# Kernel optimization log

Hardware: AMD Instinct MI355X
Metric: run time of the kernel (lower is better)

The kernel has to match this reference:

```python
"""Two layers of a bidirectional hybrid encoder trunk with parallel head groups.

Each layer: adaLN modulation of a parameter-free LayerNorm of the stream by a
per-sequence conditioning vector c; ONE combined input projection whose columns
are partitioned into
  group A (chunked spatial-gating MLP, gMLP style, 8 channel groups x 128),
  group B (2-D neighbourhood attention over the 64-wide token grid, 16 heads x 64),
each with its own SiLU gate path (Mamba-style widening); the gated group outputs
are concatenated and passed through ONE output projection; then DeepNorm
post-LayerNorm: x <- LN(alpha * x + (1 + gate_c) * y).

Inputs:  x (BATCH, SEQ, D_MODEL), c (BATCH, D_MODEL), per-layer weights stacked on a
leading DEPTH axis.  Output: (BATCH, SEQ, D_MODEL).
"""
import jax, jax.numpy as jnp
from jax import lax
import numpy as np

D_MODEL = 2048
BATCH = 2
SEQ = 8192
DEPTH = 2

D_MIX = D_MODEL
D_SGU = D_MIX // 2
D_NA = D_MIX - D_SGU
SGU_CHUNK = 128
SGU_GROUP = 128
SGU_GROUPS = D_SGU // SGU_GROUP
NA_HEAD_DIM = 64
NA_HEADS = D_NA // NA_HEAD_DIM
GRID_W = 64
NA_KH_MAX = 8
NA_KW = 16
NA_QC = 16
NA_KC = NA_QC + NA_KW
IN_SPLITS = (D_SGU, 2 * D_SGU, 3 * D_SGU, 3 * D_SGU + D_NA, 3 * D_SGU + 2 * D_NA, 3 * D_SGU + 3 * D_NA)
D_IN = 3 * D_SGU + 4 * D_NA
DEEPNORM_ALPHA = (2 * DEPTH) ** 0.25
DEEPNORM_BETA = (8 * DEPTH) ** -0.25
ADA_SCALE = 0.1
LN_EPS = 1e-5


def _layernorm(x, g=None, b=None):
    xf = x.astype(jnp.float32)
    mu = jnp.mean(xf, axis=-1, keepdims=True)
    var = jnp.mean(jnp.square(xf - mu), axis=-1, keepdims=True)
    y = (xf - mu) * lax.rsqrt(var + LN_EPS)
    if g is not None:
        y = y * g.astype(jnp.float32) + b.astype(jnp.float32)
    return y.astype(x.dtype)


def _spatial_gating(u, v, z, norm_g, norm_b, w_s, b_s):
    """u * (W_s LN(v) + b) * silu(z), W_s mixing the 128 positions of each chunk, per channel group."""
    B, T, _ = u.shape
    n_chunks = T // SGU_CHUNK
    vg = v.reshape(B, T, SGU_GROUPS, SGU_GROUP)
    vg = _layernorm(vg, norm_g.reshape(SGU_GROUPS, SGU_GROUP), norm_b.reshape(SGU_GROUPS, SGU_GROUP))
    vc = vg.reshape(B, n_chunks, SGU_CHUNK, SGU_GROUPS, SGU_GROUP)
    sv = jnp.einsum('gpq,bnqgc->bnpgc', w_s, vc) + b_s.T[None, None, :, :, None]
    return u * sv.reshape(B, T, D_SGU) * jax.nn.silu(z)


def _na_tables(rows):
    """Static index tables for the clamped 2-D neighbourhood (numpy, from static shapes)."""
    kh = min(NA_KH_MAX, rows)
    r = np.arange(rows)
    row_start = np.clip(r - kh // 2, 0, rows - kh)
    row_bias_idx = row_start[:, None] + np.arange(kh)[None, :] - r[:, None] + NA_KH_MAX - 1
    ncb = GRID_W // NA_QC
    qc0 = np.arange(ncb) * NA_QC
    band_start = np.clip(qc0 - NA_KW // 2, 0, GRID_W - NA_KC)
    band_cols = band_start[:, None] + np.arange(NA_KC)[None, :]
    q_cols = qc0[:, None] + np.arange(NA_QC)[None, :]
    win_start = np.clip(q_cols - NA_KW // 2, 0, GRID_W - NA_KW)
    col_valid = ((band_cols[:, None, :] >= win_start[:, :, None])
                 & (band_cols[:, None, :] < win_start[:, :, None] + NA_KW))
    col_bias_idx = np.clip(band_cols[:, None, :] - q_cols[:, :, None] + NA_KW - 1, 0, 2 * NA_KW - 2)
    return (kh, row_start.astype(np.int32), row_bias_idx.astype(np.int32),
            band_cols.astype(np.int32), col_valid, col_bias_idx.astype(np.int32))


def _neighbourhood_attention(q, k, v, rpb):
    """q, k, v: (B, T, H, dh); each query attends to its clamped kh x NA_KW grid window."""
    B, T, H, dh = q.shape
    rows = T // GRID_W
    kh, row_start, row_bias_idx, band_cols, col_valid, col_bias_idx = _na_tables(rows)
    ncb = GRID_W // NA_QC
    to_grid = lambda a: a.reshape(B, rows, GRID_W, H, dh).transpose(0, 3, 1, 2, 4)
    kg, vg = to_grid(k), to_grid(v)
    q_rows = to_grid(q).reshape(B, H, rows, ncb, NA_QC, dh).transpose(2, 0, 1, 3, 4, 5)
    valid = jnp.asarray(col_valid)[None, None, :, :, None, :]
    col_bias_idx = jnp.asarray(col_bias_idx)[:, :, None, :]
    band_cols = jnp.asarray(band_cols)
    scale = dh ** -0.5

    def one_row(args):
        q_r, rs, rbi = args
        k_r = lax.dynamic_slice_in_dim(kg, rs, kh, axis=2)
        v_r = lax.dynamic_slice_in_dim(vg, rs, kh, axis=2)
        k_b = jnp.take(k_r, band_cols, axis=3)
        v_b = jnp.take(v_r, band_cols, axis=3)
        s = jnp.einsum('bhcqd,bhicxd->bhcqix', q_r, k_b).astype(jnp.float32) * scale
        bias = rpb[:, rbi[None, None, :, None], col_bias_idx]
        s = jnp.where(valid, s + bias[None].astype(jnp.float32), -1e30)
        p = jax.nn.softmax(s.reshape(B, H, ncb, NA_QC, kh * NA_KC), axis=-1)
        p = p.reshape(s.shape).astype(v.dtype)
        return jnp.einsum('bhcqix,bhicxd->bhcqd', p, v_b)

    out = lax.map(one_row, (q_rows, jnp.asarray(row_start), jnp.asarray(row_bias_idx)))
    out = out.reshape(rows, B, H, GRID_W, dh).transpose(1, 0, 3, 2, 4)
    return out.reshape(B, T, H * dh)


def setup_inputs(seed: int = 0) -> dict:
    key = jax.random.key(seed)
    ks = jax.random.split(key, 14)
    f32 = jnp.float32
    n = lambda k, s: jax.random.normal(k, s, f32)
    return {
        "x": n(ks[0], (BATCH, SEQ, D_MODEL)),
        "c": n(ks[1], (BATCH, D_MODEL)),
        "w_ada": n(ks[2], (DEPTH, D_MODEL, 3 * D_MODEL)) * (D_MODEL ** -0.5) * ADA_SCALE,
        "b_ada": n(ks[3], (DEPTH, 3 * D_MODEL)) * 0.01,
        "w_in": n(ks[4], (DEPTH, D_MODEL, D_IN)) * (D_MODEL ** -0.5),
        "sgu_norm_g": 1.0 + 0.02 * n(ks[5], (DEPTH, D_SGU)),
        "sgu_norm_b": 0.02 * n(ks[6], (DEPTH, D_SGU)),
        "w_spatial": n(ks[7], (DEPTH, SGU_GROUPS, SGU_CHUNK, SGU_CHUNK)) * (SGU_CHUNK ** -0.5),
        "b_spatial": 1.0 + 0.02 * n(ks[8], (DEPTH, SGU_GROUPS, SGU_CHUNK)),
        "rpb": 0.1 * n(ks[9], (DEPTH, NA_HEADS, 2 * NA_KH_MAX - 1, 2 * NA_KW - 1)),
        "w_out": n(ks[10], (DEPTH, D_MIX, D_MODEL)) * (D_MIX ** -0.5) * DEEPNORM_BETA,
        "ln_g": 1.0 + 0.02 * n(ks[11], (DEPTH, D_MODEL)),
        "ln_b": 0.02 * n(ks[12], (DEPTH, D_MODEL)),
    }


def reference(x, c, w_ada, b_ada, w_in, sgu_norm_g, sgu_norm_b, w_spatial, b_spatial, rpb, w_out, ln_g, ln_b):
    B, T, _ = x.shape
    for l in range(DEPTH):
        mod = jax.nn.silu(c) @ w_ada[l] + b_ada[l]
        shift, scale, gate = jnp.split(mod[:, None, :], 3, axis=-1)
        h = _layernorm(x) * (1.0 + scale) + shift
        proj = h @ w_in[l]
        u, v, z_a, q, k, v_b, z_b = jnp.split(proj, IN_SPLITS, axis=-1)
        y_a = _spatial_gating(jax.nn.gelu(u, approximate=False), jax.nn.gelu(v, approximate=False), z_a,
                              sgu_norm_g[l], sgu_norm_b[l], w_spatial[l], b_spatial[l])
        hs = (B, T, NA_HEADS, NA_HEAD_DIM)
        y_b = _neighbourhood_attention(q.reshape(hs), k.reshape(hs), v_b.reshape(hs), rpb[l]) * jax.nn.silu(z_b)
        y = jnp.concatenate([y_a, y_b], axis=-1) @ w_out[l]
        x = _layernorm(DEEPNORM_ALPHA * x + (1.0 + gate) * y, ln_g[l], ln_b[l])
    return x
```

## Files before the change

kernel.hip:

```cpp
#include <hip/hip_runtime.h>
#include <cstdio>
#include <cstdint>

#ifndef MK_N_LAUNCHES
#define MK_N_LAUNCHES 1
#endif

#define LAS __attribute__((address_space(3)))
#define GAS __attribute__((address_space(1)))
typedef unsigned short bf16_t;
typedef short bf16x8 __attribute__((ext_vector_type(8)));
typedef float f32x4 __attribute__((ext_vector_type(4)));
typedef float f32x2 __attribute__((ext_vector_type(2)));
typedef unsigned u32x4 __attribute__((ext_vector_type(4)));
typedef unsigned u32x2 __attribute__((ext_vector_type(2)));

constexpr int BATCH = 2, T = 8192, D = 2048, M = BATCH * T, DIN = 7168, DS = 1024, NG = 8, NH = 16, DEPTH = 2;
constexpr int NMOD = 3 * D;
constexpr float LN_EPS = 1e-5f;
constexpr float DN_ALPHA = 1.4142135623730951f;

typedef __bf16 bf16v2 __attribute__((ext_vector_type(2)));
__device__ __forceinline__ unsigned cvt_pk_bf16(float lo, float hi) { const f32x2 v = {lo, hi}; const bf16v2 r = __builtin_convertvector(v, bf16v2); return __builtin_bit_cast(unsigned, r); }
__device__ __forceinline__ float bf_lo(unsigned w) { return __builtin_bit_cast(float, w << 16); }
// ... 283 lines not shown
            xb_add(&bar[XB_XGEN(b.x)], 1u);
            asm volatile("s_waitcnt vmcnt(0)" ::: "memory");
        } else {
            XB_SPIN(xb_ld(&bar[XB_XGEN(b.x)]) == gen, bar);
            __builtin_amdgcn_fence(__ATOMIC_ACQUIRE, "agent");
            asm volatile("s_waitcnt vmcnt(0)" ::: "memory");
        }
    }
    __syncthreads();
}

struct Frame {
    LAS unsigned char* lds;
    int tid, lane, wave, vcu, G;
};

#define DPP_ADD(v, ctrl) ((v) + __builtin_bit_cast(float, __builtin_amdgcn_update_dpp(0, __builtin_bit_cast(int, (v)), (ctrl), 0xf, 0xf, true)))
__device__ __forceinline__ float wave_sum(float v) {
    v = DPP_ADD(v, 0xB1);
    v = DPP_ADD(v, 0x4E);
    v = DPP_ADD(v, 0x141);
    v = DPP_ADD(v, 0x140);
    const int vi = __builtin_bit_cast(int, v);
    const float r0 = __builtin_bit_cast(float, __builtin_amdgcn_readlane(vi, 0)), r1 = __builtin_bit_cast(float, __builtin_amdgcn_readlane(vi, 16));
    const float r2 = __builtin_bit_cast(float, __builtin_amdgcn_readlane(vi, 32)), r3 = __builtin_bit_cast(float, __builtin_amdgcn_readlane(vi, 48));
    return (r0 + r1) + (r2 + r3);
}

__device__ __forceinline__ void p0_transpose_item(const float* W, int N, bf16_t* WT, int K, int k0, int n0, int drow0, LAS float* scr, int lane) {
#pragma unroll 8
    for (int i = 0; i < 32; ++i) { const int kk = 2 * i + (lane >> 5); scr[kk * 33 + (lane & 31)] = __builtin_nontemporal_load(W + (size_t)(k0 + kk) * N + n0 + (lane & 31)); }
    LDS_WAIT(); asm volatile("" ::: "memory");
    const int c = lane & 7;
#pragma unroll
    for (int j = 0; j < 4; ++j) { const int n = (lane >> 3) + 8 * j; const LAS float* s = scr + (8 * c) * 33 + n;
        u32x4 o; o.x = cvt_pk_bf16(s[0 * 33], s[1 * 33]); o.y = cvt_pk_bf16(s[2 * 33], s[3 * 33]); o.z = cvt_pk_bf16(s[4 * 33], s[5 * 33]); o.w = cvt_pk_bf16(s[6 * 33], s[7 * 33]);
        *(u32x4*)(WT + (size_t)(drow0 + n) * K + k0 + 8 * c) = o; }
    LDS_WAIT(); asm volatile("" ::: "memory");
}
__device__ __forceinline__ int win_dest_row(int n0) {
    const int s = n0 >> 10, ch = n0 & 1023;
    switch (s) {
        case 0: return 256 * (ch >> 7) + (ch & 127);
        case 1: return 5120 + ch;
        case 2: return 256 * (ch >> 7) + 128 + (ch & 127);
        case 3: return 2048 + ch;
        case 4: return 3072 + ch;
        case 5: return 6144 + ch;
        default: return 4096 + ch;
    }
}
__device__ __forceinline__ void p0_weights(const Frame& F, const float* w_in, const float* w_out, bf16_t* WIN, bf16_t* WOUT, int l, int gw, int NGW) {
    LAS float* scr = (LAS float*)(F.lds + F.wave * 16384);
    constexpr int I_IN = (D / 64) * (DIN / 32), I_OUT = (D / 64) * (D / 32), I_L = I_IN + I_OUT;
    for (int it = gw; it < I_L; it += NGW) {
        int r = it;
        if (r < I_IN) { const int kb = r / (DIN / 32), nb = r % (DIN / 32);
            p0_transpose_item(w_in + (size_t)l * D * DIN, DIN, WIN + (size_t)l * DIN * D, D, 64 * kb, 32 * nb, win_dest_row(32 * nb), scr, F.lane); }
        else { r -= I_IN; const int kb = r / (D / 32), nb = r % (D / 32);
            p0_transpose_item(w_out + (size_t)l * D * D, D, WOUT + (size_t)l * D * D, D, 64 * kb, 32 * nb, 32 * nb, scr, F.lane); }
    }
}
__device__ __forceinline__ void p0_prologue(const Frame& F, const float* c_in, const float* w_ada, const float* b_ada, const float* w_in, const float* w_out, const float* w_sp,
                                            float* MOD, bf16_t* WIN, bf16_t* WOUT, bf16_t* WSB) {
    LAS float* sc = (LAS float*)F.lds;
    LAS float* red = (LAS float*)(F.lds + 16384);
    constexpr int NCH = 48, NIT = NMOD / NCH;
    for (int it = F.vcu; it < DEPTH * NIT; it += F.G) {
        for (int i = F.tid; i < BATCH * D; i += 512) sc[i] = silu_f(c_in[i]);
        __syncthreads();
        const int l = it / NIT, n0 = (it % NIT) * NCH;
        const int ln = F.lane < NCH ? F.lane : NCH - 1;
        const float* W = w_ada + (size_t)l * D * NMOD + n0 + ln;
        const int k0 = F.wave * 256;
        float a0 = 0.f, a1 = 0.f;
#pragma unroll 16
        for (int k = 0; k < 256; ++k) { const float w = __builtin_nontemporal_load(W + (size_t)(k0 + k) * NMOD); a0 += sc[k0 + k] * w; a1 += sc[D + k0 + k] * w; }
        red[(F.wave * 2 + 0) * 64 + F.lane] = a0; red[(F.wave * 2 + 1) * 64 + F.lane] = a1;
        __syncthreads();
        if (F.tid < 128 && (F.tid & 63) < NCH) { const int b = F.tid >> 6, lc = F.tid & 63; float s = 0.f;
#pragma unroll
            for (int w = 0; w < 8; ++w) s += red[(w * 2 + b) * 64 + lc];
            MOD[(size_t)(l * BATCH + b) * NMOD + n0 + lc] = s + b_ada[(size_t)l * NMOD + n0 + lc]; }
        __syncthreads();
    }
    p0_weights(F, w_in, w_out, WIN, WOUT, 0, F.vcu * 8 + F.wave, F.G * 8);
    const int gw = F.vcu * 8 + F.wave, NGW = F.G * 8;
    for (int i = (gw * 64 + F.lane) * 4; i < DEPTH * NG * 128 * 128; i += NGW * 64 * 4) { const f32x4 v = *(const f32x4*)(w_sp + i); u32x2 o; o.x = cvt_pk_bf16(v[0], v[1]); o.y = cvt_pk_bf16(v[2], v[3]); *(u32x2*)(WSB + i) = o; }
}

struct LnStage { const bf16_t* y; const float* g; const float* b; };
__device__ __forceinline__ void ln_row_norm(f32x4 (&v)[8], float& rstd) {
    float s = 0.f;
#pragma unroll
    for (int j = 0; j < 8; ++j) s += (v[j][0] + v[j][1]) + (v[j][2] + v[j][3]);
    const float mean = wave_sum(s) * (1.f / D); float s2 = 0.f;
#pragma unroll
    for (int j = 0; j < 8; ++j) { v[j] = v[j] - mean; s2 += (v[j][0] * v[j][0] + v[j][1] * v[j][1]) + (v[j][2] * v[j][2] + v[j][3] * v[j][3]); }
    rstd = __builtin_amdgcn_rsqf(wave_sum(s2) * (1.f / D) + LN_EPS);
}
__device__ __forceinline__ void ln_phase(const Frame& F, const float* src, const LnStage sa, const LnStage sb, float* xout, bool has_h, const float* modn, bf16_t* H) {
    LAS float* tga = (LAS float*)F.lds;
    LAS float* tba = tga + D; LAS float* tgb = tba + D; LAS float* tbb = tgb + D; LAS float* ts = tbb + D; LAS float* th = ts + D;
    for (int rb = F.vcu; rb < M / 64; rb += F.G) {
        const int bat = (rb * 64) / T;
        __syncthreads();
        for (int i = F.tid; i < D; i += 512) {
            if (sa.y) { tga[i] = sa.g[i]; tba[i] = sa.b[i]; }
            if (sb.y) { tgb[i] = sb.g[i]; tbb[i] = sb.b[i]; }
            if (has_h) { th[i] = modn[(size_t)bat * NMOD + i]; ts[i] = 1.0f + modn[(size_t)bat * NMOD + D + i]; }
        }
        __syncthreads();
        for (int i = 0; i < 8; ++i) {
            const size_t row = (size_t)rb * 64 + F.wave * 8 + i;
            const f32x4* xr = (const f32x4*)(src + row * D) + F.lane;
            f32x4 v[8]; u32x2 ya[8], yb[8];
#pragma unroll
            for (int j = 0; j < 8; ++j) v[j] = __builtin_nontemporal_load(xr + 64 * j);
            if (sa.y) { const u32x2* yr = (const u32x2*)(sa.y + row * D) + F.lane;
#pragma unroll
                for (int j = 0; j < 8; ++j) ya[j] = yr[64 * j]; }
            if (sb.y) { const u32x2* yr = (const u32x2*)(sb.y + row * D) + F.lane;
#pragma unroll
                for (int j = 0; j < 8; ++j) yb[j] = yr[64 * j]; }
            if (sa.y) {
#pragma unroll
                for (int j = 0; j < 8; ++j) v[j] = v[j] * DN_ALPHA + (f32x4){bf_lo(ya[j].x), bf_hi(ya[j].x), bf_lo(ya[j].y), bf_hi(ya[j].y)};
                float rstd; ln_row_norm(v, rstd);
#pragma unroll
                for (int j = 0; j < 8; ++j) v[j] = v[j] * rstd * *(const LAS f32x4*)(tga + 4 * F.lane + 256 * j) + *(const LAS f32x4*)(tba + 4 * F.lane + 256 * j);
            }
            if (sb.y) {
#pragma unroll
                for (int j = 0; j < 8; ++j) v[j] = v[j] * DN_ALPHA + (f32x4){bf_lo(yb[j].x), bf_hi(yb[j].x), bf_lo(yb[j].y), bf_hi(yb[j].y)};
                float rstd; ln_row_norm(v, rstd);
#pragma unroll
                for (int j = 0; j < 8; ++j) v[j] = v[j] * rstd * *(const LAS f32x4*)(tgb + 4 * F.lane + 256 * j) + *(const LAS f32x4*)(tbb + 4 * F.lane + 256 * j);
            }
            if (xout) { f32x4* xo = (f32x4*)(xout + row * D) + F.lane;
#pragma unroll
                for (int j = 0; j < 8; ++j) __builtin_nontemporal_store(v[j], xo + 64 * j); }
            if (has_h) {
                float rstd; ln_row_norm(v, rstd);
                u32x2* ho = (u32x2*)(H + row * D) + F.lane;
#pragma unroll
                for (int j = 0; j < 8; ++j) { const f32x4 o = v[j] * rstd * *(const LAS f32x4*)(ts + 4 * F.lane + 256 * j) + *(const LAS f32x4*)(th + 4 * F.lane + 256 * j);
                    u32x2 w; w.x = cvt_pk_bf16(o[0], o[1]); w.y = cvt_pk_bf16(o[2], o[3]); ho[64 * j] = w; }
            }
        }
    }
    __syncthreads();
}

__device__ __forceinline__ void lds_sync() { asm volatile("s_waitcnt lgkmcnt(0)" ::: "memory"); __builtin_amdgcn_s_barrier(); asm volatile("" ::: "memory"); }
constexpr int SG_LDP = 136;
constexpr int SG_W_OFF = 0, SG_VT_OFF = 34816, SG_GY_OFF = 69632, SG_RED_OFF = 104448, SG_STAT_OFF = SG_RED_OFF + 8192;
__device__ __forceinline__ void sgu_phase(const Frame& F, int l, const float* sgu_g, const float* sgu_b, const float* b_sp, const bf16_t* WSB, const bf16_t* VGT, const bf16_t* GA, bf16_t* YC) {
    LAS bf16_t* wl = (LAS bf16_t*)(F.lds + SG_W_OFF);
    LAS bf16_t* vt = (LAS bf16_t*)(F.lds + SG_VT_OFF);
    LAS bf16_t* gy = (LAS bf16_t*)(F.lds + SG_GY_OFF);
    LAS float* red = (LAS float*)(F.lds + SG_RED_OFF);
    LAS float* stat = (LAS float*)(F.lds + SG_STAT_OFF);
    const int fr = F.lane & 15, fq = F.lane >> 4;
    const int chunk = F.tid & 15, rq = F.tid >> 4;
    const int hG = F.G / 2, hf = F.vcu / hG, vl = F.vcu % hG, nitems = NG * (T / 128);
    const int per = (nitems + hG - 1) / hG;
    u32x4 vw[4], gv[4];
    float gam[4], bet[4], bsv[8];
    { const int sc = min(vl * per, nitems - 1), g = sc / (T / 128), bn = hf * (T / 128) + sc % (T / 128);
#pragma unroll
      for (int j = 0; j < 4; ++j) { vw[j] = *(const u32x4*)(VGT + ((size_t)bn * DS + g * 128 + rq + 32 * j) * 128 + 8 * chunk); gv[j] = *(const u32x4*)(GA + ((size_t)bn * 128 + rq + 32 * j) * DS + g * 128 + 8 * chunk); } }
    for (int ii = 0; ii < per;) {
      const int s_run = vl * per + ii; if (s_run >= nitems) break;
      const int g = s_run / (T / 128);
      lds_sync();
      {
            const bf16_t* Wg = WSB + ((size_t)l * NG + g) * 128 * 128;
            u32x4 wv[4];
#pragma unroll
            for (int j = 0; j < 4; ++j) wv[j] = *(const u32x4*)(Wg + (rq + 32 * j) * 128 + 8 * chunk);
#pragma unroll
            for (int j = 0; j < 4; ++j) { gam[j] = sgu_g[(size_t)l * DS + g * 128 + rq + 32 * j]; bet[j] = sgu_b[(size_t)l * DS + g * 128 + rq + 32 * j]; }
#pragma unroll
            for (int nt = 0; nt < 8; ++nt) bsv[nt] = b_sp[((size_t)l * NG + g) * 128 + 16 * nt + fr];
#pragma unroll
            for (int j = 0; j < 4; ++j) *(LAS u32x4*)(wl + (rq + 32 * j) * SG_LDP + 8 * chunk) = wv[j];
      }
      for (bool first = true; ii < per; ++ii, first = false) {
        const int s = vl * per + ii; if (s >= nitems || s / (T / 128) != g) break;
        const int bn = hf * (T / 128) + s % (T / 128);
        const size_t m0 = (size_t)bn * 128;
        if (!first) lds_sync();
#pragma unroll
        for (int j = 0; j < 4; ++j) *(LAS u32x4*)(gy + (rq + 32 * j) * SG_LDP + 8 * chunk) = gv[j];
        float x[4][8], s1[8], s2[8];
#pragma unroll
        for (int j = 0; j < 4; ++j) { x[j][0] = bf_lo(vw[j].x); x[j][1] = bf_hi(vw[j].x); x[j][2] = bf_lo(vw[j].y); x[j][3] = bf_hi(vw[j].y); x[j][4] = bf_lo(vw[j].z); x[j][5] = bf_hi(vw[j].z); x[j][6] = bf_lo(vw[j].w); x[j][7] = bf_hi(vw[j].w); }
        { const int sn = (ii + 1 < per && s + 1 < nitems) ? s + 1 : s, gn = sn / (T / 128), bnn = hf * (T / 128) + sn % (T / 128);
#pragma unroll
          for (int j = 0; j < 4; ++j) { vw[j] = *(const u32x4*)(VGT + ((size_t)bnn * DS + gn * 128 + rq + 32 * j) * 128 + 8 * chunk); gv[j] = *(const u32x4*)(GA + ((size_t)bnn * 128 + rq + 32 * j) * DS + gn * 128 + 8 * chunk); } }
#pragma unroll
        for (int e = 0; e < 8; ++e) { s1[e] = (x[0][e] + x[1][e]) + (x[2][e] + x[3][e]); s2[e] = (x[0][e] * x[0][e] + x[1][e] * x[1][e]) + (x[2][e] * x[2][e] + x[3][e] * x[3][e]);
            s1[e] += __shfl_xor(s1[e], 16); s1[e] += __shfl_xor(s1[e], 32); s2[e] += __shfl_xor(s2[e], 16); s2[e] += __shfl_xor(s2[e], 32); }
        if (fq == 0) {
            *(LAS f32x4*)(red + (F.wave * 2 + 0) * 128 + 8 * chunk) = (f32x4){s1[0], s1[1], s1[2], s1[3]}; *(LAS f32x4*)(red + (F.wave * 2 + 0) * 128 + 8 * chunk + 4) = (f32x4){s1[4], s1[5], s1[6], s1[7]};
            *(LAS f32x4*)(red + (F.wave * 2 + 1) * 128 + 8 * chunk) = (f32x4){s2[0], s2[1], s2[2], s2[3]}; *(LAS f32x4*)(red + (F.wave * 2 + 1) * 128 + 8 * chunk + 4) = (f32x4){s2[4], s2[5], s2[6], s2[7]};
        }
        lds_sync();
        if (F.tid < 128) { float a1 = 0.f, a2 = 0.f;
#pragma unroll
            for (int w = 0; w < 8; ++w) { a1 += red[(w * 2 + 0) * 128 + F.tid]; a2 += red[(w * 2 + 1) * 128 + F.tid]; }
            const float mean = a1 * (1.f / 128.f); const float var = fmaxf(a2 * (1.f / 128.f) - mean * mean, 0.f);
            stat[2 * F.tid] = mean; stat[2 * F.tid + 1] = __builtin_amdgcn_rsqf(var + LN_EPS); }
        lds_sync();
        {
            float mu[8], rs[8];
#pragma unroll
            for (int e = 0; e < 8; e += 2) { const f32x4 st4 = *(const LAS f32x4*)(stat + 2 * (8 * chunk + e)); mu[e] = st4[0]; rs[e] = st4[1]; mu[e + 1] = st4[2]; rs[e + 1] = st4[3]; }
#pragma unroll
            for (int j = 0; j < 4; ++j) { u32x4 o;
                o.x = cvt_pk_bf16((x[j][0] - mu[0]) * rs[0] * gam[j] + bet[j], (x[j][1] - mu[1]) * rs[1] * gam[j] + bet[j]);
                o.y = cvt_pk_bf16((x[j][2] - mu[2]) * rs[2] * gam[j] + bet[j], (x[j][3] - mu[3]) * rs[3] * gam[j] + bet[j]);
                o.z = cvt_pk_bf16((x[j][4] - mu[4]) * rs[4] * gam[j] + bet[j], (x[j][5] - mu[5]) * rs[5] * gam[j] + bet[j]);
                o.w = cvt_pk_bf16((x[j][6] - mu[6]) * rs[6] * gam[j] + bet[j], (x[j][7] - mu[7]) * rs[7] * gam[j] + bet[j]);
                *(LAS u32x4*)(vt + (rq + 32 * j) * SG_LDP + 8 * chunk) = o; }
        }
        lds_sync();
        {
            bf16x8 af[4];
#pragma unroll
            for (int ks = 0; ks < 4; ++ks) af[ks] = *(const LAS bf16x8*)(vt + (16 * F.wave + fr) * SG_LDP + 32 * ks + 8 * fq);
#pragma unroll
            for (int nt = 0; nt < 8; ++nt) {
                f32x4 acc = {0.f, 0.f, 0.f, 0.f};
#pragma unroll
                for (int ks = 0; ks < 4; ++ks) { const bf16x8 bfrag = *(const LAS bf16x8*)(wl + (16 * nt + fr) * SG_LDP + 32 * ks + 8 * fq);
                    acc = __builtin_amdgcn_mfma_f32_16x16x32_bf16(af[ks], bfrag, acc, 0, 0, 0); }
                const int p = 16 * nt + fr;
                const float bs = bsv[nt];
                LAS u32x2* gp = (LAS u32x2*)(gy + p * SG_LDP + 16 * F.wave + 4 * fq);
                const u32x2 gaw = *gp;
                u32x2 o; o.x = cvt_pk_bf16(bf_lo(gaw.x) * (acc[0] + bs), bf_hi(gaw.x) * (acc[1] + bs)); o.y = cvt_pk_bf16(bf_lo(gaw.y) * (acc[2] + bs), bf_hi(gaw.y) * (acc[3] + bs));
                *gp = o;
            }
        }
        lds_sync();
#pragma unroll
        for (int j = 0; j < 4; ++j) { const int p = rq + 32 * j; *(u32x4*)(YC + (m0 + p) * D + g * 128 + 8 * chunk) = *(const LAS u32x4*)(gy + p * SG_LDP + 8 * chunk); }
      }
    }
    __syncthreads();
}

struct AttnPtrs { const float* rpb; const bf16_t *Qb, *Kb, *VT, *ZB; bf16_t* YC; };
constexpr int AK_OFF = 0, AV_OFF = 73728, ATT_BIAS_OFF = 147456;
static_assert(ATT_BIAS_OFF + 15 * 32 * 4 <= LDSCTL_OFF, "attention LDS map");
static_assert(DEPTH == 2, "the LN phases chain exactly two DeepNorm stages");
__device__ __forceinline__ int kswz(int key) { return ((key >> 1) & 1) | (((key >> 3) & 3) << 1); }
__device__ __forceinline__ int rstart(int r) { return min(max(r - 4, 0), 120); }
__device__ __forceinline__ void attn_phase(const Frame& F, const AttnPtrs& P, int l) {
    const int fr = F.lane & 15, fq = F.lane >> 4, cb = F.wave & 3, rsel = F.wave >> 2;
    const int bs = min(max(16 * cb - 8, 0), 32);
    const int qcol = 16 * cb + fr;
    const int wst = min(max(qcol - 8, 0), 48);
    int ci[2][4];
#pragma unroll
    for (int X = 0; X < 2; ++X)
#pragma unroll
        for (int e = 0; e < 4; ++e) { const int kc = bs + 8 * fq + 4 * X + e; ci[X][e] = ((kc >= wst) && (kc < wst + 16)) ? min(max(kc - qcol + 15, 0), 30) : 31; }
    int koff[2][2];
#pragma unroll
    for (int X = 0; X < 2; ++X) { const int key = bs + 8 * (fr >> 2) + 4 * X + (fr & 3);
#pragma unroll
        for (int ks = 0; ks < 2; ++ks) koff[X][ks] = key * 128 + (((ks * 4 + fq) ^ kswz(key)) << 4); }
    const int voff = (((bs >> 3) + fq) * 64 + fr) * 16;
    const int kwr = (F.tid >> 3) * 128 + (((F.tid & 7) ^ kswz(F.tid >> 3)) << 4);
    const LAS float* rp = (const LAS float*)(F.lds + ATT_BIAS_OFF);
    for (int item = F.vcu; item < BATCH * NH * 8; item += F.G) {
        const int bh = item >> 3, r0 = 16 * (item & 7), b = bh >> 4, h = bh & 15;
        const size_t hb = (size_t)bh * T;
        const bf16_t* Kg = P.Kb + hb * 64 + F.tid * 8;
        const bf16_t* Vg = P.VT + hb * 64 + F.tid * 8;
        bf16_t* yb = P.YC + ((size_t)b * T + qcol) * D + DS + h * 64 + 4 * fq;
        __syncthreads();
        for (int i = F.tid; i < 15 * 32; i += 512) ((LAS float*)(F.lds + ATT_BIAS_OFF))[i] = (i & 31) == 31 ? -1.0e30f : P.rpb[((size_t)l * NH + h) * 15 * 31 + (i >> 5) * 31 + (i & 31)] * 1.4426950408889634f;
        { const int lo = rstart(r0), hi = rstart(r0 + 1) + 8;
            u32x4 kv[9], vv[9];
#pragma unroll
            for (int i = 0; i < 9; ++i) { const int kr = min(lo + i, T / 64 - 1); kv[i] = *(const u32x4*)(Kg + (size_t)kr * 4096); vv[i] = *(const u32x4*)(Vg + (size_t)kr * 4096); }
#pragma unroll
            for (int i = 0; i < 9; ++i) if (lo + i < hi) { const int slot = (lo + i) % 9;
                *(LAS u32x4*)(F.lds + AK_OFF + slot * 8192 + kwr) = kv[i]; *(LAS u32x4*)(F.lds + AV_OFF + slot * 8192 + F.tid * 16) = vv[i]; } }
        bf16x8 qf[2]; u32x2 zw[4];
        { const size_t tk = hb + (r0 + rsel) * 64 + qcol;
#pragma unroll
            for (int ks = 0; ks < 2; ++ks) qf[ks] = *(const bf16x8*)(P.Qb + tk * 64 + 32 * ks + 8 * fq);
#pragma unroll
            for (int d = 0; d < 4; ++d) zw[d] = *(const u32x2*)(P.ZB + tk * 64 + 16 * d + 4 * fq); }
        u32x2 yw[4];
        __syncthreads();
        for (int st = 0; st < 8; ++st) {
            const int ra = r0 + 2 * st, r = ra + rsel, rs = rstart(r);
            if (st > 0) {
#pragma unroll
                for (int d = 0; d < 4; ++d) *(u32x2*)(yb + (size_t)(r - 2) * 64 * D + 16 * d) = yw[d]; }
            const int nlo = rstart(ra + 1) + 8, nhi = (st < 7) ? rstart(ra + 3) + 7 : -1;
            const int kr0 = min(nlo, T / 64 - 1), kr1 = min(nlo + 1, T / 64 - 1);
            const u32x4 pk0 = *(const u32x4*)(Kg + (size_t)kr0 * 4096), pv0 = *(const u32x4*)(Vg + (size_t)kr0 * 4096);
            const u32x4 pk1 = *(const u32x4*)(Kg + (size_t)kr1 * 4096), pv1 = *(const u32x4*)(Vg + (size_t)kr1 * 4096);
            const size_t tkn = hb + min(r + 2, T / 64 - 1) * 64 + qcol;
            bf16x8 qn[2]; u32x2 zn[4];
#pragma unroll
            for (int ks = 0; ks < 2; ++ks) qn[ks] = *(const bf16x8*)(P.Qb + tkn * 64 + 32 * ks + 8 * fq);
#pragma unroll
            for (int d = 0; d < 4; ++d) zn[d] = *(const u32x2*)(P.ZB + tkn * 64 + 16 * d + 4 * fq);
            float s[8][2][4];
            float mx = -3.0e38f;
#pragma unroll
            for (int i = 0; i < 8; ++i) {
                const LAS float* rpi = rp + (rs + i - r + 7) * 32;
                const LAS unsigned char* kb = F.lds + AK_OFF + ((rs + i) % 9) * 8192;
#pragma unroll
                for (int X = 0; X < 2; ++X) {
                    f32x4 c = {rpi[ci[X][0]], rpi[ci[X][1]], rpi[ci[X][2]], rpi[ci[X][3]]};
#pragma unroll
                    for (int ks = 0; ks < 2; ++ks) c = __builtin_amdgcn_mfma_f32_16x16x32_bf16(*(const LAS bf16x8*)(kb + koff[X][ks]), qf[ks], c, 0, 0, 0);
                    s[i][X][0] = c[0]; s[i][X][1] = c[1]; s[i][X][2] = c[2]; s[i][X][3] = c[3];
                    mx = fmaxf(fmaxf(mx, c[0]), c[1]); mx = fmaxf(fmaxf(mx, c[2]), c[3]);
                }
            }
            mx = fmaxf(mx, __shfl_xor(mx, 16)); mx = fmaxf(mx, __shfl_xor(mx, 32));
#pragma unroll
            for (int i = 0; i < 8; ++i)
#pragma unroll
                for (int X = 0; X < 2; ++X)
#pragma unroll
                    for (int e = 0; e < 4; ++e) s[i][X][e] = __builtin_amdgcn_exp2f(s[i][X][e] - mx);
            f32x4 o[4], osum = {0.f, 0.f, 0.f, 0.f};
#pragma unroll
            for (int d = 0; d < 4; ++d) o[d] = (f32x4){0.f, 0.f, 0.f, 0.f};
            const bf16x8 ones = {0x3F80, 0x3F80, 0x3F80, 0x3F80, 0x3F80, 0x3F80, 0x3F80, 0x3F80};
#pragma unroll
            for (int i = 0; i < 8; ++i) {
                union { u32x4 u; bf16x8 v; } pb;
                pb.u.x = cvt_pk_bf16(s[i][0][0], s[i][0][1]); pb.u.y = cvt_pk_bf16(s[i][0][2], s[i][0][3]); pb.u.z = cvt_pk_bf16(s[i][1][0], s[i][1][1]); pb.u.w = cvt_pk_bf16(s[i][1][2], s[i][1][3]);
                const LAS unsigned char* vb = F.lds + AV_OFF + ((rs + i) % 9) * 8192 + voff;
#pragma unroll
                for (int d = 0; d < 4; ++d) o[d] = __builtin_amdgcn_mfma_f32_16x16x32_bf16(*(const LAS bf16x8*)(vb + d * 256), pb.v, o[d], 0, 0, 0);
                osum = __builtin_amdgcn_mfma_f32_16x16x32_bf16(ones, pb.v, osum, 0, 0, 0);
            }
            const float sum = osum[0];
            const float inv = 1.0f / sum;
#pragma unroll
            for (int d = 0; d < 4; ++d) {
                yw[d].x = cvt_pk_bf16(o[d][0] * inv * bf_lo(zw[d].x), o[d][1] * inv * bf_hi(zw[d].x)); yw[d].y = cvt_pk_bf16(o[d][2] * inv * bf_lo(zw[d].y), o[d][3] * inv * bf_hi(zw[d].y)); }
            __syncthreads();
            if (nlo <= nhi) { const int slot = nlo % 9; *(LAS u32x4*)(F.lds + AK_OFF + slot * 8192 + kwr) = pk0; *(LAS u32x4*)(F.lds + AV_OFF + slot * 8192 + F.tid * 16) = pv0; }
            if (nlo + 1 <= nhi) { const int slot = (nlo + 1) % 9; *(LAS u32x4*)(F.lds + AK_OFF + slot * 8192 + kwr) = pk1; *(LAS u32x4*)(F.lds + AV_OFF + slot * 8192 + F.tid * 16) = pv1; }
            __syncthreads();
            qf[0] = qn[0]; qf[1] = qn[1];
#pragma unroll
            for (int d = 0; d < 4; ++d) zw[d] = zn[d];
        }
#pragma unroll
        for (int d = 0; d < 4; ++d) *(u32x2*)(yb + (size_t)(r0 + 14 + rsel) * 64 * D + 16 * d) = yw[d];
    }
    __syncthreads();
}

struct Args { const float* in[13]; float* out; unsigned char* ws; int ph_lo, ph_hi; };
constexpr int N_PHASES = 2 + 4 * DEPTH;

typedef const __attribute__((address_space(4))) Args* ArgsP;
__device__ __forceinline__ ArgsP fresh_args() { ArgsP p = (ArgsP)__builtin_amdgcn_kernarg_segment_ptr(); asm volatile("" : "+s"(p)); return p; }
#ifndef MK_MASK
#define MK_MASK 63
#endif
#ifndef MK_REP
#define MK_REP 0
#endif
__global__ void __launch_bounds__(512, 2) mk_fwd(Args args) {
    extern __shared__ __attribute__((aligned(16))) unsigned char lds[];
    { LAS unsigned* z = (LAS unsigned*)((LAS unsigned char*)lds + LDSCTL_OFF); for (int u = threadIdx.x; u < (LDS_BYTES - LDSCTL_OFF) / 4; u += 512) z[u] = 0u; }
    __syncthreads();
    const int lo = args.ph_lo, hi = args.ph_hi;
    const unsigned half_ = ((blockIdx.x & 7u) >> 2) & 1u;
    XcdBarrier bar, barh; bar.bar = (unsigned*)(args.ws + WS_CTL) + CW_BAR; bar.x = 0; bar.st = nullptr; bar.expect = gridDim.x; barh = bar;
    if (hi - lo > 1) {
        bar = xcd_barrier_post((unsigned*)(args.ws + WS_CTL) + CW_BAR, (volatile LAS unsigned*)((LAS unsigned char*)lds + MISC_OFF) + 8, gridDim.x);
        barh = xcd_barrier_post((unsigned*)(args.ws + WS_CTL) + CW_BAR + (1 + half_) * XCD_BAR_WORDS, (volatile LAS unsigned*)((LAS unsigned char*)lds + MISC_OFF) + 10, gridDim.x / 2);
    }
    const bool split_ok = (gridDim.x % 16) == 0;

    for (int ph = lo; ph < hi; ++ph) {
      const int kind_ = ph == 0 ? 1 : (ph == 1 ? 2 : (((ph - 2) & 3) == 0 ? 4 : (((ph - 2) & 3) == 1 ? 64 : (((ph - 2) & 3) == 2 ? 32 : 2))));
      const int nrep_ = (MK_REP & kind_) ? 2 : 1;
      for (int rep_ = 0; rep_ < nrep_; ++rep_) {
        ArgsP ap = fresh_args();
        unsigned char* ws = ap->ws;
        int tid_ = threadIdx.x, bx = blockIdx.x, G_ = gridDim.x;
        asm volatile("" : "+v"(tid_)); asm volatile("" : "+s"(bx), "+s"(G_));
        Frame F; F.lds = (LAS unsigned char*)lds; F.tid = tid_; F.lane = tid_ & 63; F.wave = __builtin_amdgcn_readfirstlane(tid_ >> 6);
        F.G = G_; F.vcu = (G_ % 8 == 0) ? (bx % 8) * (G_ / 8) + bx / 8 : bx;
        if (ph == 0) {
            if (MK_MASK & 1) p0_prologue(F, ap->in[1], ap->in[2], ap->in[3], ap->in[4], ap->in[10], ap->in[7], (float*)(ws + WS_MOD), (bf16_t*)(ws + WS_WIN), (bf16_t*)(ws + WS_WOUT), (bf16_t*)(ws + WS_WSB));
        } else if (ph == 1) {
            if (split_ok && half_ == 1u) {
                __syncthreads();
                p0_weights(F, ap->in[4], ap->in[10], (bf16_t*)(ws + WS_WIN), (bf16_t*)(ws + WS_WOUT), 1, (F.vcu - F.G / 2) * 8 + F.wave, (F.G / 2) * 8);
                __syncthreads();
            } else if (!split_ok) { __syncthreads(); p0_weights(F, ap->in[4], ap->in[10], (bf16_t*)(ws + WS_WIN), (bf16_t*)(ws + WS_WOUT), 1, F.vcu * 8 + F.wave, F.G * 8); __syncthreads(); }
            if (MK_MASK & 2) ln_phase(F, ap->in[0], LnStage{nullptr, nullptr, nullptr}, LnStage{nullptr, nullptr, nullptr}, nullptr, true, (const float*)(ws + WS_MOD), (bf16_t*)(ws + WS_H));
        } else {
            const int l = (ph - 2) >> 2, k = (ph - 2) & 3;
            if (k == 0) { if (MK_MASK & 4) {
                const bf16_t* H = (const bf16_t*)(ws + WS_H); const bf16_t* W = (const bf16_t*)(ws + WS_WIN) + (size_t)l * DIN * D;
                pg8::Gemm g{H, W, W + (size_t)5120 * D, H, D};
                pg8::ProjOrder S; S.init(F.G, bx);
                pg8::EpiProj E{(bf16_t*)(ws + WS_GA), (bf16_t*)(ws + WS_VG), (bf16_t*)(ws + WS_Q), (bf16_t*)(ws + WS_VT)};
                pg8::gemm_phase<pg8::EpiProj, pg8::ProjOrder>(F.lds, F.tid, g, S, E); }
            } else if (k == 1) {
                for (int q_ = 0; q_ < ((MK_REP & 8) ? 2 : 1); ++q_) if (MK_MASK & 8) sgu_phase(F, l, ap->in[5], ap->in[6], ap->in[8], (const bf16_t*)(ws + WS_WSB), (const bf16_t*)(ws + WS_VG), (const bf16_t*)(ws + WS_GA), (bf16_t*)(ws + WS_H));
                for (int q_ = 0; q_ < ((MK_REP & 16) ? 2 : 1); ++q_) if (MK_MASK & 16) { const AttnPtrs P{ap->in[9], (const bf16_t*)(ws + WS_Q), (const bf16_t*)(ws + WS_K), (const bf16_t*)(ws + WS_VT), (const bf16_t*)(ws + WS_ZB), (bf16_t*)(ws + WS_H)};
                    attn_phase(F, P, l); }
            } else if (k == 2) { if (MK_MASK & 32) {
                pg8::Gemm g{(const bf16_t*)(ws + WS_H), (const bf16_t*)(ws + WS_WOUT) + (size_t)l * D * D, nullptr, nullptr, D};
                pg8::StaticOrder S; S.init(M, D, F.G, bx);
                LAS float* g1 = (LAS float*)(F.lds + pg8::STAGE_BYTES);
                { const float* gsrc = (const float*)(ws + WS_MOD) + (size_t)l * BATCH * NMOD + 2 * D;
                  for (int i = F.tid; i < BATCH * D / 4; i += 512) { const int b = i / (D / 4), c4 = i % (D / 4); *(LAS f32x4*)(g1 + b * D + c4 * 4) = *(const f32x4*)(gsrc + (size_t)b * NMOD + c4 * 4) + 1.0f; }
                  __syncthreads(); }
                pg8::EpiOut E{g1, (bf16_t*)(ws + (l == 0 ? WS_Y0 : WS_Y))};
                pg8::gemm_phase<pg8::EpiOut, pg8::StaticOrder>(F.lds, F.tid, g, S, E); }
            } else {
                const LnStage s0{(const bf16_t*)(ws + WS_Y0), ap->in[11], ap->in[12]};
                if (l == 0) { if (MK_MASK & 2) ln_phase(F, ap->in[0], s0, LnStage{nullptr, nullptr, nullptr}, nullptr, true, (const float*)(ws + WS_MOD) + (size_t)BATCH * NMOD, (bf16_t*)(ws + WS_H)); }
                else { const LnStage s1{(const bf16_t*)(ws + WS_Y), ap->in[11] + D, ap->in[12] + D};
                    if (MK_MASK & 2) ln_phase(F, ap->in[0], s0, s1, ap->out, false, nullptr, nullptr); }
            }
        }
        if (ph + 1 < hi || rep_ + 1 < nrep_) {
            if (ph == 0 || !split_ok) xcd_barrier(bar);
            else {
                if (ph == 5 && half_ == 0u && threadIdx.x == 0) {
                    unsigned* hc = (unsigned*)(ws + WS_CTL) + CW_HANDOFF; unsigned sp = 0;
                    while (xb_ld(hc) < gridDim.x / 2) { __builtin_amdgcn_s_sleep(2); if (++sp > (1u << 22)) break; }
                }
                xcd_barrier(barh);
                if (ph == 1 && half_ == 1u && threadIdx.x == 0 && rep_ == 0) xb_add((unsigned*)(ws + WS_CTL) + CW_HANDOFF, 1u);
            }
        }
      }
    }
}

extern "C" void kernel_launch(void* const* d_in, const int* in_sizes, int n_in, void* d_out, int out_size, void* d_ws, size_t ws_size, hipStream_t stream) {
    static int grid = 0;
    if (grid == 0) {
        if (n_in != 13 || out_size != M * D || ws_size < WS_END) { fprintf(stderr, "kernel_launch: unexpected shapes (n_in %d, out %d, ws %zu)\n", n_in, out_size, ws_size); grid = -1; return; }
        int dev = 0, cus = 0, per_cu = 0;
        if (hipGetDevice(&dev) != hipSuccess || hipDeviceGetAttribute(&cus, hipDeviceAttributeMultiprocessorCount, dev) != hipSuccess) { grid = -1; return; }
        if (hipFuncSetAttribute((const void*)mk_fwd, hipFuncAttributeMaxDynamicSharedMemorySize, LDS_BYTES) != hipSuccess) { fprintf(stderr, "kernel_launch: hipFuncSetAttribute failed\n"); grid = -1; return; }
        if (hipOccupancyMaxActiveBlocksPerMultiprocessor(&per_cu, (const void*)mk_fwd, 512, LDS_BYTES) != hipSuccess || per_cu < 1) { fprintf(stderr, "kernel_launch: occupancy query reports %d blocks per CU\n", per_cu); per_cu = 1; }
        (void)hipGetLastError();
        grid = cus;
    }
    if (grid < 0) return;
    (void)hipMemsetAsync((char*)d_ws + WS_CTL, 0, CTL_ZERO_BYTES, stream);
    Args a{};
    for (int i = 0; i < 13; ++i) a.in[i] = (const float*)d_in[i];
    a.out = (float*)d_out; a.ws = (unsigned char*)d_ws;
    if (MK_N_LAUNCHES == 1) { a.ph_lo = 0; a.ph_hi = N_PHASES; hipLaunchKernelGGL(mk_fwd, dim3(grid), dim3(512), LDS_BYTES, stream, a); }
    else { for (int p = 0; p < N_PHASES; ++p) { a.ph_lo = p; a.ph_hi = p + 1; hipLaunchKernelGGL(mk_fwd, dim3(grid), dim3(512), LDS_BYTES, stream, a); } }
}
```

Measured before the change: 1.248 ms.

## Prefetch attention K/V tiles during SGU tail and across attention items

```diff
diff --git a/kernel.hip b/kernel.hip
--- a/kernel.hip
+++ b/kernel.hip
@@ -459,10 +459,27 @@
     __syncthreads();
 }
 
+struct AttnPtrs { const float* rpb; const bf16_t *Qb, *Kb, *VT, *ZB; bf16_t* YC; };
+constexpr int AK_OFF = 0, AV_OFF = 73728, ATT_BIAS_OFF = 147456;
+static_assert(ATT_BIAS_OFF + 15 * 32 * 4 <= LDSCTL_OFF, "attention LDS map");
+static_assert(DEPTH == 2, "the LN phases chain exactly two DeepNorm stages");
+__device__ __forceinline__ int kswz(int key) { return ((key >> 1) & 1) | (((key >> 3) & 3) << 1); }
+__device__ __forceinline__ int rstart(int r) { return min(max(r - 4, 0), 120); }
+struct AttnPre { u32x4 kv[9], vv[9]; };
+template <bool VPART>
+__device__ __forceinline__ void attn_issue(const Frame& F, const AttnPtrs& P, int item, AttnPre& A) {
+    const int bh = item >> 3, r0 = 16 * (item & 7);
+    const bf16_t* g = (VPART ? P.VT : P.Kb) + (size_t)bh * T * 64 + F.tid * 8;
+    const int lo = rstart(r0);
+#pragma unroll
+    for (int i = 0; i < 9; ++i) { const int kr = min(lo + i, T / 64 - 1); const u32x4 w = *(const u32x4*)(g + (size_t)kr * 4096); if (VPART) A.vv[i] = w; else A.kv[i] = w; }
+}
+
 __device__ __forceinline__ void lds_sync() { asm volatile("s_waitcnt lgkmcnt(0)" ::: "memory"); __builtin_amdgcn_s_barrier(); asm volatile("" ::: "memory"); }
 constexpr int SG_LDP = 136;
 constexpr int SG_W_OFF = 0, SG_VT_OFF = 34816, SG_GY_OFF = 69632, SG_RED_OFF = 104448, SG_STAT_OFF = SG_RED_OFF + 8192;
-__device__ __forceinline__ void sgu_phase(const Frame& F, int l, const float* sgu_g, const float* sgu_b, const float* b_sp, const bf16_t* WSB, const bf16_t* VGT, const bf16_t* GA, bf16_t* YC) {
+template <bool B> struct BoolTag { static constexpr bool value = B; };
+__device__ __forceinline__ void sgu_phase(const Frame& F, int l, const float* sgu_g, const float* sgu_b, const float* b_sp, const bf16_t* WSB, const bf16_t* VGT, const bf16_t* GA, bf16_t* YC, const AttnPtrs& AP, AttnPre& A) {
     LAS bf16_t* wl = (LAS bf16_t*)(F.lds + SG_W_OFF);
     LAS bf16_t* vt = (LAS bf16_t*)(F.lds + SG_VT_OFF);
     LAS bf16_t* gy = (LAS bf16_t*)(F.lds + SG_GY_OFF);
@@ -472,38 +489,34 @@
     const int chunk = F.tid & 15, rq = F.tid >> 4;
     const int hG = F.G / 2, hf = F.vcu / hG, vl = F.vcu % hG, nitems = NG * (T / 128);
     const int per = (nitems + hG - 1) / hG;
+    const int s0 = vl * per, n_my = max(0, min(per, nitems - s0));
     u32x4 vw[4], gv[4];
-    float gam[4], bet[4], bsv[8];
-    { const int sc = min(vl * per, nitems - 1), g = sc / (T / 128), bn = hf * (T / 128) + sc % (T / 128);
+    float gam[4], bet[4];
+    LAS float* bl = stat + 256;
+    { const int sc = min(s0, nitems - 1), g = sc / (T / 128), bn = hf * (T / 128) + sc % (T / 128);
 #pragma unroll
       for (int j = 0; j < 4; ++j) { vw[j] = *(const u32x4*)(VGT + ((size_t)bn * DS + g * 128 + rq + 32 * j) * 128 + 8 * chunk); gv[j] = *(const u32x4*)(GA + ((size_t)bn * 128 + rq + 32 * j) * DS + g * 128 + 8 * chunk); } }
-    for (int ii = 0; ii < per;) {
-      const int s_run = vl * per + ii; if (s_run >= nitems) break;
-      const int g = s_run / (T / 128);
-      lds_sync();
-      {
+    auto load_group = [&](int g) __attribute__((always_inline)) {
             const bf16_t* Wg = WSB + ((size_t)l * NG + g) * 128 * 128;
             u32x4 wv[4];
 #pragma unroll
             for (int j = 0; j < 4; ++j) wv[j] = *(const u32x4*)(Wg + (rq + 32 * j) * 128 + 8 * chunk);
 #pragma unroll
             for (int j = 0; j < 4; ++j) { gam[j] = sgu_g[(size_t)l * DS + g * 128 + rq + 32 * j]; bet[j] = sgu_b[(size_t)l * DS + g * 128 + rq + 32 * j]; }
-#pragma unroll
-            for (int nt = 0; nt < 8; ++nt) bsv[nt] = b_sp[((size_t)l * NG + g) * 128 + 16 * nt + fr];
+            if (F.tid < 128) bl[F.tid] = b_sp[((size_t)l * NG + g) * 128 + F.tid];
 #pragma unroll
             for (int j = 0; j < 4; ++j) *(LAS u32x4*)(wl + (rq + 32 * j) * SG_LDP + 8 * chunk) = wv[j];
-      }
-      for (bool first = true; ii < per; ++ii, first = false) {
-        const int s = vl * per + ii; if (s >= nitems || s / (T / 128) != g) break;
+    };
+    auto item_body = [&](int s, int g, auto last_tag) __attribute__((always_inline)) {
         const int bn = hf * (T / 128) + s % (T / 128);
         const size_t m0 = (size_t)bn * 128;
-        if (!first) lds_sync();
 #pragma unroll
         for (int j = 0; j < 4; ++j) *(LAS u32x4*)(gy + (rq + 32 * j) * SG_LDP + 8 * chunk) = gv[j];
         float x[4][8], s1[8], s2[8];
 #pragma unroll
         for (int j = 0; j < 4; ++j) { x[j][0] = bf_lo(vw[j].x); x[j][1] = bf_hi(vw[j].x); x[j][2] = bf_lo(vw[j].y); x[j][3] = bf_hi(vw[j].y); x[j][4] = bf_lo(vw[j].z); x[j][5] = bf_hi(vw[j].z); x[j][6] = bf_lo(vw[j].w); x[j][7] = bf_hi(vw[j].w); }
-        { const int sn = (ii + 1 < per && s + 1 < nitems) ? s + 1 : s, gn = sn / (T / 128), bnn = hf * (T / 128) + sn % (T / 128);
+        if constexpr (decltype(last_tag)::value) attn_issue<false>(F, AP, F.vcu, A);
+        else { const int sn = s + 1, gn = sn / (T / 128), bnn = hf * (T / 128) + sn % (T / 128);
 #pragma unroll
           for (int j = 0; j < 4; ++j) { vw[j] = *(const u32x4*)(VGT + ((size_t)bnn * DS + gn * 128 + rq + 32 * j) * 128 + 8 * chunk); gv[j] = *(const u32x4*)(GA + ((size_t)bnn * 128 + rq + 32 * j) * DS + gn * 128 + 8 * chunk); } }
 #pragma unroll
@@ -544,7 +557,7 @@
                 for (int ks = 0; ks < 4; ++ks) { const bf16x8 bfrag = *(const LAS bf16x8*)(wl + (16 * nt + fr) * SG_LDP + 32 * ks + 8 * fq);
                     acc = __builtin_amdgcn_mfma_f32_16x16x32_bf16(af[ks], bfrag, acc, 0, 0, 0); }
                 const int p = 16 * nt + fr;
-                const float bs = bsv[nt];
+                const float bs = bl[p];
                 LAS u32x2* gp = (LAS u32x2*)(gy + p * SG_LDP + 16 * F.wave + 4 * fq);
                 const u32x2 gaw = *gp;
                 u32x2 o; o.x = cvt_pk_bf16(bf_lo(gaw.x) * (acc[0] + bs), bf_hi(gaw.x) * (acc[1] + bs)); o.y = cvt_pk_bf16(bf_lo(gaw.y) * (acc[2] + bs), bf_hi(gaw.y) * (acc[3] + bs));
@@ -554,50 +567,54 @@
         lds_sync();
 #pragma unroll
         for (int j = 0; j < 4; ++j) { const int p = rq + 32 * j; *(u32x4*)(YC + (m0 + p) * D + g * 128 + 8 * chunk) = *(const LAS u32x4*)(gy + p * SG_LDP + 8 * chunk); }
-      }
-    }
+    };
+    int ii = 0, g_cur = -1;
+    while (ii < n_my - 1) {
+        const int g = (s0 + ii) / (T / 128);
+        lds_sync();
+        load_group(g); g_cur = g;
+        for (bool first = true; ii < n_my - 1 && (s0 + ii) / (T / 128) == g; ++ii, first = false) { if (!first) lds_sync(); item_body(s0 + ii, g, BoolTag<false>{}); }
+    }
+    if (n_my > 0) { const int s = s0 + n_my - 1, g = s / (T / 128);
+        lds_sync();
+        if (g != g_cur) load_group(g);
+        item_body(s, g, BoolTag<true>{}); }
+    else attn_issue<false>(F, AP, F.vcu, A);
     __syncthreads();
 }
 
-struct AttnPtrs { const float* rpb; const bf16_t *Qb, *Kb, *VT, *ZB; bf16_t* YC; };
-constexpr int AK_OFF = 0, AV_OFF = 73728, ATT_BIAS_OFF = 147456;
-static_assert(ATT_BIAS_OFF + 15 * 32 * 4 <= LDSCTL_OFF, "attention LDS map");
-static_assert(DEPTH == 2, "the LN phases chain exactly two DeepNorm stages");
-__device__ __forceinline__ int kswz(int key) { return ((key >> 1) & 1) | (((key >> 3) & 3) << 1); }
-__device__ __forceinline__ int rstart(int r) { return min(max(r - 4, 0), 120); }
-__device__ __forceinline__ void attn_phase(const Frame& F, const AttnPtrs& P, int l) {
-    const int fr = F.lane & 15, fq = F.lane >> 4, cb = F.wave & 3, rsel = F.wave >> 2;
-    const int bs = min(max(16 * cb - 8, 0), 32);
-    const int qcol = 16 * cb + fr;
-    const int wst = min(max(qcol - 8, 0), 48);
-    int ci[2][4];
-#pragma unroll
-    for (int X = 0; X < 2; ++X)
-#pragma unroll
-        for (int e = 0; e < 4; ++e) { const int kc = bs + 8 * fq + 4 * X + e; ci[X][e] = ((kc >= wst) && (kc < wst + 16)) ? min(max(kc - qcol + 15, 0), 30) : 31; }
-    int koff[2][2];
-#pragma unroll
-    for (int X = 0; X < 2; ++X) { const int key = bs + 8 * (fr >> 2) + 4 * X + (fr & 3);
-#pragma unroll
-        for (int ks = 0; ks < 2; ++ks) koff[X][ks] = key * 128 + (((ks * 4 + fq) ^ kswz(key)) << 4); }
-    const int voff = (((bs >> 3) + fq) * 64 + fr) * 16;
+__device__ __forceinline__ void attn_phase(const Frame& F, const AttnPtrs& P, int l, AttnPre& A) {
     const int kwr = (F.tid >> 3) * 128 + (((F.tid & 7) ^ kswz(F.tid >> 3)) << 4);
     const LAS float* rp = (const LAS float*)(F.lds + ATT_BIAS_OFF);
     for (int item = F.vcu; item < BATCH * NH * 8; item += F.G) {
         const int bh = item >> 3, r0 = 16 * (item & 7), b = bh >> 4, h = bh & 15;
         const size_t hb = (size_t)bh * T;
+        attn_issue<true>(F, P, item, A);
+        __syncthreads();
+        { const int lo = rstart(r0), hi = rstart(r0 + 1) + 8;
+#pragma unroll
+            for (int i = 0; i < 9; ++i) if (lo + i < hi) { const int slot = (lo + i) % 9;
+                *(LAS u32x4*)(F.lds + AK_OFF + slot * 8192 + kwr) = A.kv[i]; *(LAS u32x4*)(F.lds + AV_OFF + slot * 8192 + F.tid * 16) = A.vv[i]; } }
+        int lane_ = F.lane; asm volatile("" : "+v"(lane_));
+        const int fr = lane_ & 15, fq = lane_ >> 4, cb = F.wave & 3, rsel = F.wave >> 2;
+        const int bs = min(max(16 * cb - 8, 0), 32);
+        const int qcol = 16 * cb + fr;
+        const int wst = min(max(qcol - 8, 0), 48);
+        int ci[2][4];
+#pragma unroll
+        for (int X = 0; X < 2; ++X)
+#pragma unroll
+            for (int e = 0; e < 4; ++e) { const int kc = bs + 8 * fq + 4 * X + e; ci[X][e] = ((kc >= wst) && (kc < wst + 16)) ? min(max(kc - qcol + 15, 0), 30) : 31; }
+        int koff[2][2];
+#pragma unroll
+        for (int X = 0; X < 2; ++X) { const int key = bs + 8 * (fr >> 2) + 4 * X + (fr & 3);
+#pragma unroll
+            for (int ks = 0; ks < 2; ++ks) koff[X][ks] = key * 128 + (((ks * 4 + fq) ^ kswz(key)) << 4); }
+        const int voff = (((bs >> 3) + fq) * 64 + fr) * 16;
         const bf16_t* Kg = P.Kb + hb * 64 + F.tid * 8;
         const bf16_t* Vg = P.VT + hb * 64 + F.tid * 8;
         bf16_t* yb = P.YC + ((size_t)b * T + qcol) * D + DS + h * 64 + 4 * fq;
-        __syncthreads();
         for (int i = F.tid; i < 15 * 32; i += 512) ((LAS float*)(F.lds + ATT_BIAS_OFF))[i] = (i & 31) == 31 ? -1.0e30f : P.rpb[((size_t)l * NH + h) * 15 * 31 + (i >> 5) * 31 + (i & 31)] * 1.4426950408889634f;
-        { const int lo = rstart(r0), hi = rstart(r0 + 1) + 8;
-            u32x4 kv[9], vv[9];
-#pragma unroll
-            for (int i = 0; i < 9; ++i) { const int kr = min(lo + i, T / 64 - 1); kv[i] = *(const u32x4*)(Kg + (size_t)kr * 4096); vv[i] = *(const u32x4*)(Vg + (size_t)kr * 4096); }
-#pragma unroll
-            for (int i = 0; i < 9; ++i) if (lo + i < hi) { const int slot = (lo + i) % 9;
-                *(LAS u32x4*)(F.lds + AK_OFF + slot * 8192 + kwr) = kv[i]; *(LAS u32x4*)(F.lds + AV_OFF + slot * 8192 + F.tid * 16) = vv[i]; } }
         bf16x8 qf[2]; u32x2 zw[4];
         { const size_t tk = hb + (r0 + rsel) * 64 + qcol;
 #pragma unroll
@@ -671,6 +688,7 @@
         }
 #pragma unroll
         for (int d = 0; d < 4; ++d) *(u32x2*)(yb + (size_t)(r0 + 14 + rsel) * 64 * D + 16 * d) = yw[d];
+        if (item + F.G < BATCH * NH * 8) attn_issue<false>(F, P, item + F.G, A);
     }
     __syncthreads();
 }
@@ -727,9 +745,10 @@
                 pg8::EpiProj E{(bf16_t*)(ws + WS_GA), (bf16_t*)(ws + WS_VG), (bf16_t*)(ws + WS_Q), (bf16_t*)(ws + WS_VT)};
                 pg8::gemm_phase<pg8::EpiProj, pg8::ProjOrder>(F.lds, F.tid, g, S, E); }
             } else if (k == 1) {
-                for (int q_ = 0; q_ < ((MK_REP & 8) ? 2 : 1); ++q_) if (MK_MASK & 8) sgu_phase(F, l, ap->in[5], ap->in[6], ap->in[8], (const bf16_t*)(ws + WS_WSB), (const bf16_t*)(ws + WS_VG), (const bf16_t*)(ws + WS_GA), (bf16_t*)(ws + WS_H));
-                for (int q_ = 0; q_ < ((MK_REP & 16) ? 2 : 1); ++q_) if (MK_MASK & 16) { const AttnPtrs P{ap->in[9], (const bf16_t*)(ws + WS_Q), (const bf16_t*)(ws + WS_K), (const bf16_t*)(ws + WS_VT), (const bf16_t*)(ws + WS_ZB), (bf16_t*)(ws + WS_H)};
-                    attn_phase(F, P, l); }
+                const AttnPtrs P{ap->in[9], (const bf16_t*)(ws + WS_Q), (const bf16_t*)(ws + WS_K), (const bf16_t*)(ws + WS_VT), (const bf16_t*)(ws + WS_ZB), (bf16_t*)(ws + WS_H)};
+                AttnPre pre;
+                sgu_phase(F, l, ap->in[5], ap->in[6], ap->in[8], (const bf16_t*)(ws + WS_WSB), (const bf16_t*)(ws + WS_VG), (const bf16_t*)(ws + WS_GA), (bf16_t*)(ws + WS_H), P, pre);
+                attn_phase(F, P, l, pre);
             } else if (k == 2) { if (MK_MASK & 32) {
                 pg8::Gemm g{(const bf16_t*)(ws + WS_H), (const bf16_t*)(ws + WS_WOUT) + (size_t)l * D * D, nullptr, nullptr, D};
                 pg8::StaticOrder S; S.init(M, D, F.G, bx);
```

Result: no change. 1.245 ms (-0.2%).
